# Kernel optimization log

Measured on AMD Instinct MI355X. Metric: run time of the kernel, lower is better.

Reference implementation:

```python
import math
import jax
import jax.numpy as jnp
from jax import lax

D_MODEL = 1024
BATCH = 16
SEQ = 4096
DEPTH = 4

GRID_W = 64
CTX_LEN = 256
EPS = 1e-6
ROPE_THETA = 10000.0
Q_BLOCK = 128

BRANCH_WIDTH = D_MODEL // 2
N_BRANCH = 3
DA_HEADS = 4
DA_V_DIM = BRANCH_WIDTH // DA_HEADS
DA_QK_DIM = DA_V_DIM // 2
POOL_WINDOWS = (2, 4, 8, 16)
POOL_GROUPS = 4
POOL_GROUP = BRANCH_WIDTH // POOL_GROUPS
WA_HEAD_DIM = 64
WA_HEADS = BRANCH_WIDTH // WA_HEAD_DIM
WA_KV_HEADS = 2
WA_GROUP = WA_HEADS // WA_KV_HEADS
WA_WINDOW = 128
WA_BLOCK = 128
D_FF = ((8 * D_MODEL + 3 * 256 - 1) // (3 * 256)) * 256
IN_SPLITS = (
    DA_HEADS * 2 * DA_QK_DIM,
    DA_HEADS * 2 * DA_QK_DIM,
    DA_HEADS * DA_V_DIM,
    BRANCH_WIDTH,
    WA_HEADS * WA_HEAD_DIM,
    WA_KV_HEADS * WA_HEAD_DIM,
    WA_KV_HEADS * WA_HEAD_DIM,
    N_BRANCH * D_MODEL,
)
IN_WIDTH = (3 * DA_HEADS * 2 * DA_QK_DIM - DA_HEADS * 2 * DA_QK_DIM + DA_HEADS * DA_V_DIM
            + BRANCH_WIDTH + WA_HEADS * WA_HEAD_DIM + 2 * WA_KV_HEADS * WA_HEAD_DIM
            + N_BRANCH * D_MODEL)


def rms_norm(x, g):
    xf = x.astype(jnp.float32)
    y = xf * lax.rsqrt(jnp.mean(xf * xf, axis=-1, keepdims=True) + EPS)
    return (y * g.astype(jnp.float32)).astype(x.dtype)


def modulate(x, g, shift, scale):
    return rms_norm(x, g) * (1 + scale) + shift


def axial_rope_tables(n, dim):
    rows = n // GRID_W
    row = jnp.repeat(jnp.arange(rows, dtype=jnp.float32), GRID_W)
    col = jnp.tile(jnp.arange(GRID_W, dtype=jnp.float32), rows)
    n_freq = dim // 4
    inv = ROPE_THETA ** (-jnp.arange(n_freq, dtype=jnp.float32) / n_freq)
    ang = jnp.concatenate([row[:, None] * inv, col[:, None] * inv], axis=-1)
    return jnp.cos(ang), jnp.sin(ang)


def apply_rope(x, cos, sin):
    shp = (cos.shape[0],) + (1,) * (x.ndim - 3) + (cos.shape[1],)
    cs = cos.reshape(shp).astype(x.dtype)
    sn = sin.reshape(shp).astype(x.dtype)
    x1 = x[..., 0::2]
    x2 = x[..., 1::2]
    return jnp.stack([x1 * cs - x2 * sn, x1 * sn + x2 * cs], axis=-1).reshape(x.shape)


def split_mixer_inputs(z):
    b, n = z.shape[:2]
    parts = []
    start = 0
    for w in IN_SPLITS:
        parts.append(z[..., start:start + w])
        start += w
    qa, ka, va, u, qw, kw, vw, gates = parts
    return (qa.reshape(b, n, DA_HEADS, 2, DA_QK_DIM),
            ka.reshape(b, n, DA_HEADS, 2, DA_QK_DIM),
            va.reshape(b, n, DA_HEADS, DA_V_DIM),
            u,
            qw.reshape(b, n, WA_HEADS, WA_HEAD_DIM),
            kw.reshape(b, n, WA_KV_HEADS, WA_HEAD_DIM),
            vw.reshape(b, n, WA_KV_HEADS, WA_HEAD_DIM),
            gates)


def diff_attention(q, k, v, lam, g_sub, lam_init):
    b, nq = q.shape[:2]
    nb = nq // Q_BLOCK
    qb = q.reshape((b, nb, Q_BLOCK) + q.shape[2:]).swapaxes(0, 1)
    scale = DA_QK_DIM ** -0.5

    def one(qblk):
        s = jnp.einsum('bqhsd,bkhsd->bhsqk', qblk, k).astype(jnp.float32) * scale
        p = jax.nn.softmax(s, axis=-1)
        a = p[:, :, 0] - lam * p[:, :, 1]
        return jnp.einsum('bhqk,bkhe->bqhe', a.astype(v.dtype), v)

    o = lax.map(one, qb).swapaxes(0, 1).reshape(b, nq, DA_HEADS, DA_V_DIM)
    o = rms_norm(o, g_sub) * (1 - lam_init)
    return o.reshape(b, nq, DA_HEADS * DA_V_DIM)


def multiscale_pool(u, w_pool, pool_scale):
    b, n, _ = u.shape
    uf = u.reshape(b, n, POOL_GROUPS, POOL_GROUP).astype(jnp.float32)
    csum = jnp.concatenate([jnp.zeros((b, 1, POOL_GROUPS, POOL_GROUP), jnp.float32),
                            lax.cumsum(uf, axis=1)], axis=1)
    w = jnp.array(POOL_WINDOWS, dtype=jnp.int32)
    t = jnp.arange(n, dtype=jnp.int32)[:, None]
    lo = jnp.clip(t - w // 2, 0, n)
    hi = jnp.clip(t + w - w // 2, 0, n)
    grp = jnp.arange(POOL_GROUPS)[None, :]
    wsum = csum[:, hi, grp] - csum[:, lo, grp]
    count = (hi - lo).astype(jnp.float32)[..., None]
    pooled = (wsum / count - uf).astype(u.dtype)
    y = jnp.einsum('bngc,gcd->bngd', pooled, w_pool).reshape(b, n, BRANCH_WIDTH)
    return y * pool_scale


def sink_softmax(s, sink):
    sk = sink.astype(jnp.float32)[:, :, None, None]
    m = jnp.maximum(jnp.max(s, axis=-1, keepdims=True), sk)
    e = jnp.exp(s - m)
    return e / (jnp.sum(e, axis=-1, keepdims=True) + jnp.exp(sk - m))


def window_sink_attention(q, k, v, kc, vc, sink):
    b, n = q.shape[:2]
    nb = n // WA_BLOCK
    pad = ((0, 0), (WA_BLOCK, WA_BLOCK), (0, 0), (0, 0))
    kp = jnp.pad(k, pad)
    vp = jnp.pad(v, pad)
    qb = q.reshape(b, nb, WA_BLOCK, WA_KV_HEADS, WA_GROUP, WA_HEAD_DIM).swapaxes(0, 1)
    sink_g = sink.reshape(WA_KV_HEADS, WA_GROUP)
    scale = WA_HEAD_DIM ** -0.5
    band = 3 * WA_BLOCK
    rel = jnp.arange(band)[None, :] - WA_BLOCK - jnp.arange(WA_BLOCK)[:, None]
    band_ok = jnp.abs(rel) <= WA_WINDOW

    def one(args):
        i, qblk = args
        kb = lax.dynamic_slice_in_dim(kp, i * WA_BLOCK, band, axis=1)
        vb = lax.dynamic_slice_in_dim(vp, i * WA_BLOCK, band, axis=1)
        kpos = (i - 1) * WA_BLOCK + jnp.arange(band)
        ok = band_ok & ((kpos >= 0) & (kpos < n))[None, :]
        s_band = jnp.einsum('bqkgd,bjkd->bkgqj', qblk, kb).astype(jnp.float32) * scale
        s_band = jnp.where(ok, s_band, -jnp.inf)
        s_ctx = jnp.einsum('bqkgd,bjkd->bkgqj', qblk, kc).astype(jnp.float32) * scale
        p = sink_softmax(jnp.concatenate([s_band, s_ctx], axis=-1), sink_g)
        vv = jnp.concatenate([vb, vc], axis=1)
        return jnp.einsum('bkgqj,bjkd->bqkgd', p.astype(v.dtype), vv)

    o = lax.map(one, (jnp.arange(nb, dtype=jnp.int32), qb))
    return o.swapaxes(0, 1).reshape(b, n, WA_HEADS * WA_HEAD_DIM)


def context_sink_attention(q, k, v, sink):
    b, n = q.shape[:2]
    qg = q.reshape(b, n, WA_KV_HEADS, WA_GROUP, WA_HEAD_DIM)
    s = jnp.einsum('bqkgd,bjkd->bkgqj', qg, k).astype(jnp.float32) * WA_HEAD_DIM ** -0.5
    p = sink_softmax(s, sink.reshape(WA_KV_HEADS, WA_GROUP))
    o = jnp.einsum('bkgqj,bjkd->bqkgd', p.astype(v.dtype), v)
    return o.reshape(b, n, WA_HEADS * WA_HEAD_DIM)


def merge_branches(ya, yb, yc, gates, w_branch, w_out):
    b, n = gates.shape[:2]
    g = jax.nn.sigmoid(gates.reshape(b, n, N_BRANCH, D_MODEL))
    m = (g[:, :, 0] * (ya @ w_branch[0]) + g[:, :, 1] * (yb @ w_branch[1])
         + g[:, :, 2] * (yc @ w_branch[2]))
    return m @ w_out


def swiglu(h, w_in, w_out):
    gate, up = jnp.split(h @ w_in, 2, axis=-1)
    return (jax.nn.silu(gate) * up) @ w_out


def setup_inputs(seed: int = 0) -> dict:
    key = jax.random.key(seed)
    ks = jax.random.split(key, 17)

    def nrm(k, shape, s):
        return jax.random.normal(k, shape, jnp.float32) * s

    return {
        'x': nrm(ks[0], (BATCH, SEQ, D_MODEL), 1.0),
        'c': nrm(ks[1], (BATCH, D_MODEL), 1.0),
        'ctx': nrm(ks[2], (BATCH, CTX_LEN, D_MODEL), 1.0),
        'c_ctx': nrm(ks[3], (D_MODEL,), 1.0),
        'w_ada': nrm(ks[4], (DEPTH, D_MODEL, 6 * D_MODEL), 0.5 * D_MODEL ** -0.5),
        'b_ada': nrm(ks[5], (DEPTH, 6 * D_MODEL), 0.02),
        'norm_g': 1.0 + nrm(ks[6], (DEPTH, 4, D_MODEL), 0.02),
        'w_in': nrm(ks[7], (DEPTH, D_MODEL, IN_WIDTH), D_MODEL ** -0.5),
        'da_lambda': nrm(ks[8], (DEPTH, 4, DA_QK_DIM), 0.1),
        'da_subln_g': 1.0 + nrm(ks[9], (DEPTH, DA_V_DIM), 0.02),
        'pool_w': nrm(ks[10], (DEPTH, POOL_GROUPS, POOL_GROUP, POOL_GROUP), POOL_GROUP ** -0.5),
        'pool_scale': 1.0 + nrm(ks[11], (DEPTH, BRANCH_WIDTH), 0.02),
        'wa_sink': nrm(ks[12], (DEPTH, WA_HEADS), 0.5),
        'w_branch': nrm(ks[13], (DEPTH, N_BRANCH, BRANCH_WIDTH, D_MODEL), BRANCH_WIDTH ** -0.5),
        'w_out': nrm(ks[14], (DEPTH, D_MODEL, D_MODEL), D_MODEL ** -0.5),
        'w_ffn_in': nrm(ks[15], (DEPTH, D_MODEL, 2 * D_FF), D_MODEL ** -0.5),
        'w_ffn_out': nrm(ks[16], (DEPTH, D_FF, D_MODEL), D_FF ** -0.5),
    }


def reference(x, c, ctx, c_ctx, w_ada, b_ada, norm_g, w_in, da_lambda, da_subln_g,
              pool_w, pool_scale, wa_sink, w_branch, w_out, w_ffn_in, w_ffn_out):
    n = x.shape[1]
    cos_a, sin_a = axial_rope_tables(n, DA_QK_DIM)
    cos_w, sin_w = axial_rope_tables(n, WA_HEAD_DIM)
    xc = ctx
    for l in range(DEPTH):
        mod_x = jnp.split((jax.nn.silu(c) @ w_ada[l] + b_ada[l])[:, None, :], 6, axis=-1)
        mod_c = jnp.split((jax.nn.silu(c_ctx) @ w_ada[l] + b_ada[l])[None, None, :], 6, axis=-1)
        lam_init = 0.8 - 0.6 * math.exp(-0.3 * l)
        lp = da_lambda[l].astype(jnp.float32)
        lam = jnp.exp(jnp.sum(lp[0] * lp[1])) - jnp.exp(jnp.sum(lp[2] * lp[3])) + lam_init

        hc = modulate(xc, norm_g[l, 0], mod_c[0], mod_c[1])
        qac, kac, vac, uc, qwc, kwc, vwc, gatec = split_mixer_inputs(hc @ w_in[l])

        h = modulate(x, norm_g[l, 0], mod_x[0], mod_x[1])
        qa, ka, va, u, qw, kw, vw, gate = split_mixer_inputs(h @ w_in[l])
        qa = apply_rope(qa, cos_a, sin_a)
        ka = apply_rope(ka, cos_a, sin_a)
        qw = apply_rope(qw, cos_w, sin_w)
        kw = apply_rope(kw, cos_w, sin_w)
        ya = diff_attention(qa, jnp.concatenate([ka, kac], axis=1),
                            jnp.concatenate([va, vac], axis=1), lam, da_subln_g[l], lam_init)
        yb = multiscale_pool(u, pool_w[l], pool_scale[l])
        yc = window_sink_attention(qw, kw, vw, kwc, vwc, wa_sink[l])
        mix = merge_branches(ya, yb, yc, gate, w_branch[l], w_out[l])
        x = x + mod_x[2] * rms_norm(mix, norm_g[l, 1])
        h2 = modulate(x, norm_g[l, 2], mod_x[3], mod_x[4])
        x = x + mod_x[5] * rms_norm(swiglu(h2, w_ffn_in[l], w_ffn_out[l]), norm_g[l, 3])

        if l < DEPTH - 1:
            yac = diff_attention(qac, kac, vac, lam, da_subln_g[l], lam_init)
            ybc = multiscale_pool(uc, pool_w[l], pool_scale[l])
            ycc = context_sink_attention(qwc, kwc, vwc, wa_sink[l])
            mixc = merge_branches(yac, ybc, ycc, gatec, w_branch[l], w_out[l])
            xc = xc + mod_c[2] * rms_norm(mixc, norm_g[l, 1])
            h2c = modulate(xc, norm_g[l, 2], mod_c[3], mod_c[4])
            xc = xc + mod_c[5] * rms_norm(swiglu(h2c, w_ffn_in[l], w_ffn_out[l]), norm_g[l, 3])
    return x
```

## Files before the change

kernel.hip:

```cpp
#include <hip/hip_runtime.h>
#include <hip/hip_cooperative_groups.h>
#include <cstdio>
#include <cstdint>
namespace cg = cooperative_groups;

#define LAS __attribute__((address_space(3)))
typedef unsigned short bf16_t;
typedef short bf16x8 __attribute__((ext_vector_type(8)));
typedef short s16x4 __attribute__((ext_vector_type(4)));
typedef float f32x4 __attribute__((ext_vector_type(4)));
typedef float f32x16 __attribute__((ext_vector_type(16)));
typedef unsigned u32x4 __attribute__((ext_vector_type(4)));
typedef unsigned u32x2 __attribute__((ext_vector_type(2)));
#define DI __device__ __forceinline__
#define GAS __attribute__((address_space(1)))

constexpr int NBATCH = 16, SEQ = 4096, CTXL = 256, NB = SEQ + CTXL  , ROWS = NBATCH * NB  ;
constexpr int DM = 1024, DEPTH = 4, INW = 5888, DFF = 2816, ZLD = INW, MODW = 6 * DM, NMOD = 17;
constexpr float EPS = 1e-6f;
constexpr int ZC_QA = 0, ZC_KA = 512, ZC_VA = 1024, ZC_U = 1536, ZC_QW = 2048, ZC_KW = 2560, ZC_VW = 2688, ZC_G = 2816, ZC_M = 1024, ZC_PL = 512;
constexpr size_t MiB = 1u << 20;
constexpr size_t WS_LAM = 0, WS_TAB = 4096, WS_BAR = 128 * 1024, WS_MOD = 1 * MiB, WS_ROPE = 3 * MiB, WS_SS = 4 * MiB, WS_WB = 9 * MiB, WS_XC = 42 * MiB, WS_H = 58 * MiB, WS_Z = 194 * MiB, WS_WB2 = 976 * MiB, WS_END = 1010 * MiB;
constexpr size_t WB_IN = 0, WB_BR = (size_t)INW * DM * 2, WB_O = WB_BR + (size_t)DM * 1536 * 2, WB_FI = WB_O + (size_t)DM * DM * 2, WB_FO = WB_FI + (size_t)2 * DFF * DM * 2, WB_END = WB_FO + (size_t)DM * DFF * 2;
static_assert(WS_WB + WB_END <= WS_XC && WS_H + (size_t)ROWS * DM * 2 <= WS_Z && WS_Z + (size_t)ROWS * ZLD * 2 <= WS_WB2 && WS_WB2 + WB_END <= WS_END, "ws map");
// ... 436 lines not shown
    for (int r = 0; r < 16; ++r) p1[r] = fmaf(p1[r], CL2, mnC);
#pragma unroll
    for (int r = 0; r < 16; ++r) p0[r] = __builtin_amdgcn_exp2f(p0[r]);
}
DI void finishSM(f32x16& p0, f32x16& p1, float alpha, float& l_reg, bf16x8& pa0, bf16x8& pa1, bf16x8& pa2, bf16x8& pa3) {
#pragma unroll
    for (int r = 0; r < 16; ++r) p1[r] = __builtin_amdgcn_exp2f(p1[r]);
    float ps = 0.f;
#pragma unroll
    for (int r = 0; r < 16; ++r) ps += p0[r];
#pragma unroll
    for (int r = 0; r < 16; ++r) ps += p1[r];
    { auto rr = __builtin_amdgcn_permlane32_swap(__float_as_uint(ps), __float_as_uint(ps), false, false); ps = __uint_as_float(rr[0]) + __uint_as_float(rr[1]); }
    l_reg = l_reg * alpha + ps;
#define ATT_PK4(P, BASE, OUT) do { unsigned a0 = cvtpk(P[BASE + 0], P[BASE + 1]), a1 = cvtpk(P[BASE + 2], P[BASE + 3]); \
    unsigned b0_ = cvtpk(P[BASE + 4], P[BASE + 5]), b1_ = cvtpk(P[BASE + 6], P[BASE + 7]); \
    auto r0 = __builtin_amdgcn_permlane32_swap(a0, b0_, false, false); auto r1 = __builtin_amdgcn_permlane32_swap(a1, b1_, false, false); \
    u32x4 w = {r0[0], r1[0], r0[1], r1[1]}; OUT = __builtin_bit_cast(bf16x8, w); } while (0)
    ATT_PK4(p0, 0, pa0); ATT_PK4(p0, 8, pa1); ATT_PK4(p1, 0, pa2); ATT_PK4(p1, 8, pa3);
#undef ATT_PK4
}
DI void qkt64(f32x16& p0, f32x16& p1, const LAS unsigned char* Kb, const bf16x8 (&qr)[4], int r32, int hi) {
#pragma unroll
    for (int r = 0; r < 16; ++r) { p0[r] = 0.f; p1[r] = 0.f; }
#pragma unroll
    for (int d0 = 0; d0 < 4; ++d0) { const int cb = d0 * 32 + hi * 16;
        const bf16x8 b0 = *(const LAS bf16x8*)(Kb + r32 * KROWB + cb), b1 = *(const LAS bf16x8*)(Kb + (32 + r32) * KROWB + cb);
        p0 = __builtin_amdgcn_mfma_f32_32x32x16_bf16(b0, qr[d0], p0, 0, 0, 0);
        p1 = __builtin_amdgcn_mfma_f32_32x32x16_bf16(b1, qr[d0], p1, 0, 0, 0); }
}
DI void pv128(f32x16 (&o)[4], int vb, bf16x8 pa0, bf16x8 pa1, bf16x8 pa2, bf16x8 pa3) {
    pv_one<128, 0>(o[0], vb, pa0, pa1, pa2, pa3); pv_one<128, 1>(o[1], vb, pa0, pa1, pa2, pa3); pv_one<128, 2>(o[2], vb, pa0, pa1, pa2, pa3); pv_one<128, 3>(o[3], vb, pa0, pa1, pa2, pa3);
}
struct PassDesc { const bf16_t* Zb; size_t qoff; int kcol, vcol, t0; };
struct PassRegs { bf16x8 qr[4]; bf16x8 ksE, v0E, v1E, ksO, v0O, v1O; };
DI void attn_pass_pipe(LAS unsigned char* lds, const PassDesc P, int NT, f32x16 (&o)[4], float& l_out, PassRegs& R, bool pre, bool has_next, const PassDesc N) {
    const bf16_t* __restrict__ Zb = P.Zb; const size_t qoff = P.qoff; const int kcol = P.kcol, vcol = P.vcol, t0 = P.t0;
    int tid_ = threadIdx.x; asm volatile("" : "+v"(tid_));
    const int tid = tid_, wid = tid >> 6, lane = tid & 63, r32 = lane & 31, hi = lane >> 5;
    LAS unsigned char* Kl = lds + L_K; LAS unsigned char* Vl = lds + L_V; LAS float* wsf = (LAS float*)(lds + L_WS) + wid * 64;
    bf16x8 (&qr)[4] = R.qr;
    if (!pre) {
#pragma unroll
        for (int d0 = 0; d0 < 4; ++d0) qr[d0] = *(const bf16x8*)(Zb + qoff + (size_t)r32 * ZLD + d0 * 16 + hi * 8);
    }
    const int krow_t = tid >> 3, kch = tid & 7;
    const bf16_t* kgp = Zb + (size_t)t0 * 64 * ZLD + (size_t)krow_t * ZLD + kcol + kch * 8; const int kl = krow_t * KROWB + kch * 16;
    const int sr = tid >> 4, sc = (tid & 15) * 8;
    const bf16_t* vgp0 = Zb + (size_t)t0 * 64 * ZLD + (size_t)sr * ZLD + vcol + sc; const bf16_t* vgp1 = vgp0 + (size_t)32 * ZLD;
    const int vl0 = v_st<128>(sr, sc), vl1 = v_st<128>(32 + sr, sc);
    const int vb0 = (int)(uintptr_t)Vl + v_rd_base(lane);
    constexpr size_t TSTEP = (size_t)64 * ZLD;
    bf16x8 &ksE = R.ksE, &v0E = R.v0E, &v1E = R.v1E, &ksO = R.ksO, &v0O = R.v0O, &v1O = R.v1O;
#define PP_LOADE(j) do { ksE = *(const bf16x8*)(kgp + (size_t)(j) * TSTEP); v0E = *(const bf16x8*)(vgp0 + (size_t)(j) * TSTEP); v1E = *(const bf16x8*)(vgp1 + (size_t)(j) * TSTEP); } while (0)
#define PP_LOADO(j) do { ksO = *(const bf16x8*)(kgp + (size_t)(j) * TSTEP); v0O = *(const bf16x8*)(vgp0 + (size_t)(j) * TSTEP); v1O = *(const bf16x8*)(vgp1 + (size_t)(j) * TSTEP); } while (0)
#define PP_WRITEE() do { *(LAS bf16x8*)(Kl + kl) = ksE; *(LAS bf16x8*)(Vl + vl0) = v0E; *(LAS bf16x8*)(Vl + vl1) = v1E; } while (0)
#define PP_WRITEO() do { *(LAS bf16x8*)(Kl + KBUF + kl) = ksO; *(LAS bf16x8*)(Vl + VBUF + vl0) = v0O; *(LAS bf16x8*)(Vl + VBUF + vl1) = v1O; } while (0)
#define PP_RESC(a) do { if (__any((a) < 1.f)) { if (hi == 0) wsf[r32] = (a); asm volatile("s_waitcnt lgkmcnt(0)" ::: "memory"); \
    _Pragma("unroll") for (int r = 0; r < 16; ++r) { const float a_ = wsf[crow(r, hi)]; _Pragma("unroll") for (int d = 0; d < 4; ++d) o[d][r] *= a_; } } } while (0)
#define PP_SB() __builtin_amdgcn_sched_barrier(0)
    float m_reg = -1e30f, l_reg = 0.f;
#pragma unroll
    for (int d = 0; d < 4; ++d)
#pragma unroll
        for (int r = 0; r < 16; ++r) o[d][r] = 0.f;
    f32x16 pA0, pA1, pB0, pB1; float mnA, mnB, alA, alB; bf16x8 pa0, pa1, pa2, pa3;
    if (__builtin_amdgcn_readfirstlane(wid) >= 4) __builtin_amdgcn_s_setprio(1);
    if (!pre) PP_LOADE(0);
    PP_WRITEE(); __syncthreads();
    qkt64(pA0, pA1, Kl, qr, r32, hi); partialSM(pA0, pA1, m_reg, mnA, alA);
    if (!pre) PP_LOADO(1);
    PP_LOADE(2);
    PP_WRITEO(); __syncthreads();
    for (int j = 1; j + 1 < NT; j += 2) {
        PP_SB(); qkt64(pB0, pB1, Kl + KBUF, qr, r32, hi);
        finishSM(pA0, pA1, alA, l_reg, pa0, pa1, pa2, pa3); PP_SB();
        PP_LOADO(j + 2); PP_SB();
        pv128(o, vb0, pa0, pa1, pa2, pa3); partialSM(pB0, pB1, m_reg, mnB, alB);
        __syncthreads(); PP_WRITEE();
        PP_RESC(alB); __syncthreads();
        PP_SB(); qkt64(pA0, pA1, Kl, qr, r32, hi);
        finishSM(pB0, pB1, alB, l_reg, pa0, pa1, pa2, pa3); PP_SB();
        if (j + 3 < NT) PP_LOADE(j + 3); PP_SB();
        pv128(o, vb0 + VBUF, pa0, pa1, pa2, pa3); partialSM(pA0, pA1, m_reg, mnA, alA);
        __syncthreads(); PP_WRITEO();
        PP_RESC(alA); __syncthreads();
    }
    PP_SB(); qkt64(pB0, pB1, Kl + KBUF, qr, r32, hi);
    finishSM(pA0, pA1, alA, l_reg, pa0, pa1, pa2, pa3); PP_SB();
    if (has_next) {
        const bf16_t* nk = N.Zb + (size_t)N.t0 * 64 * ZLD + (size_t)krow_t * ZLD + N.kcol + kch * 8;
        const bf16_t* nv0 = N.Zb + (size_t)N.t0 * 64 * ZLD + (size_t)sr * ZLD + N.vcol + sc; const bf16_t* nv1 = nv0 + (size_t)32 * ZLD;
#pragma unroll
        for (int d0 = 0; d0 < 4; ++d0) qr[d0] = *(const bf16x8*)(N.Zb + N.qoff + (size_t)r32 * ZLD + d0 * 16 + hi * 8);
        ksE = *(const bf16x8*)nk; v0E = *(const bf16x8*)nv0; v1E = *(const bf16x8*)nv1;
        ksO = *(const bf16x8*)(nk + TSTEP); v0O = *(const bf16x8*)(nv0 + TSTEP); v1O = *(const bf16x8*)(nv1 + TSTEP);
    }
    PP_SB();
    pv128(o, vb0, pa0, pa1, pa2, pa3); partialSM(pB0, pB1, m_reg, mnB, alB);
    __syncthreads(); PP_RESC(alB);
    finishSM(pB0, pB1, alB, l_reg, pa0, pa1, pa2, pa3); PP_SB();
    pv128(o, vb0 + VBUF, pa0, pa1, pa2, pa3);
    __builtin_amdgcn_s_setprio(0);
    __syncthreads();
    l_out = l_reg;
#undef PP_LOADE
#undef PP_LOADO
#undef PP_WRITEE
#undef PP_WRITEO
#undef PP_RESC
#undef PP_SB
}
DI void row_rcp(LAS unsigned char* lds, float l, float (&rli)[16]) {
    int tid_ = threadIdx.x; asm volatile("" : "+v"(tid_));
    const int tid = tid_, wid = tid >> 6, lane = tid & 63, r32 = lane & 31, hi = lane >> 5;
    LAS float* wsf = (LAS float*)(lds + L_WS) + wid * 64;
    if (hi == 0) wsf[32 + r32] = l;
    asm volatile("s_waitcnt lgkmcnt(0)" ::: "memory");
#pragma unroll
    for (int r = 0; r < 16; ++r) rli[r] = __builtin_amdgcn_rcpf(wsf[32 + crow(r, hi)]);
}
}

DI void transpose_item(const float* __restrict__ W, int N, bf16_t* WT, int ldt, int koff, int item, int nblk, bool ffnmap, LAS float* scr, int lane) {
    const int kb = item / nblk, nb = item % nblk, k0 = 64 * kb, n0 = 32 * nb;
#pragma unroll 8
    for (int i = 0; i < 32; ++i) { const int kk = 2 * i + (lane >> 5); scr[kk * 33 + (lane & 31)] = W[(size_t)(k0 + kk) * N + n0 + (lane & 31)]; }
    asm volatile("s_waitcnt lgkmcnt(0)" ::: "memory");
    const int c = lane & 7;
#pragma unroll
    for (int j = 0; j < 4; ++j) { const int n = (lane >> 3) + 8 * j; const LAS float* s = scr + (8 * c) * 33 + n;
// ... 7 lines not shown
DI void conv_weights(const Cx& a, int l, LAS unsigned char* lds, int tid, int gw, int NGW, int p_lo, int p_hi) {
    const int lane = tid & 63, wave = tid >> 6;
    LAS float* scr = (LAS float*)(lds + wave * 8704);
    unsigned char* wb = a.ws + wb_off(l);
    const float* w_in = a.inp(7) + (size_t)l * DM * INW; const float* w_br = a.inp(13) + (size_t)l * 3 * 512 * DM; const float* w_o = a.inp(14) + (size_t)l * DM * DM;
    const float* w_fi = a.inp(15) + (size_t)l * DM * 2 * DFF; const float* w_fo = a.inp(16) + (size_t)l * DFF * DM;
    constexpr int I_IN = (DM / 64) * (INW / 32), I_B = (512 / 64) * (DM / 32), I_O = (DM / 64) * (DM / 32), I_FI = (DM / 64) * (2 * DFF / 32), I_FO = (DFF / 64) * (DM / 32);
    constexpr int NITEMS = I_IN + 2 * I_B + I_O + I_FI + I_FO;
    const int np = p_hi - p_lo;
    for (int jt = gw; jt < (NITEMS / 8) * np; jt += NGW) {
        const int it = (jt / np) * 8 + p_lo + jt % np; int r = it;
        if (r < I_IN) { transpose_item(w_in, INW, (bf16_t*)(wb + WB_IN), DM, 0, r, INW / 32, false, scr, lane); continue; } r -= I_IN;
        if (r < I_B) { transpose_item(w_br, DM, (bf16_t*)(wb + WB_BR), 1536, 0, r, DM / 32, false, scr, lane); continue; } r -= I_B;
        if (r < I_B) { transpose_item(w_br + (size_t)2 * 512 * DM, DM, (bf16_t*)(wb + WB_BR), 1536, 1024, r, DM / 32, false, scr, lane); continue; } r -= I_B;
        if (r < I_O) { transpose_item(w_o, DM, (bf16_t*)(wb + WB_O), DM, 0, r, DM / 32, false, scr, lane); continue; } r -= I_O;
        if (r < I_FI) { transpose_item(w_fi, 2 * DFF, (bf16_t*)(wb + WB_FI), DM, 0, r, 2 * DFF / 32, true, scr, lane); continue; } r -= I_FI;
        transpose_item(w_fo, DM, (bf16_t*)(wb + WB_FO), DFF, 0, r, DM / 32, false, scr, lane);
    }
    const float* wp = a.inp(10) + (size_t)l * 4 * 128 * 128; const float* psc = a.inp(11) + (size_t)l * 512; const float* wb1 = w_br + (size_t)512 * DM;
    bf16_t* WbT = (bf16_t*)(wb + WB_BR);
    for (int jt = gw; jt < (512 * (DM / 64) / 8) * np; jt += NGW) { const int it = (jt / np) * 8 + p_lo + jt % np;
        const int kc = it >> 4, n = (it & 15) * 64 + lane, g = kc >> 7; const float* wrow = wp + (size_t)kc * 128; const float* pss = psc + g * 128; const float* wbc = wb1 + (size_t)(g * 128) * DM + n;
        float s0 = 0.f, s1 = 0.f, s2 = 0.f, s3 = 0.f;
#pragma unroll 4
        for (int d = 0; d < 128; d += 4) {
            s0 += wrow[d] * pss[d] * wbc[(size_t)d * DM]; s1 += wrow[d + 1] * pss[d + 1] * wbc[(size_t)(d + 1) * DM];
            s2 += wrow[d + 2] * pss[d + 2] * wbc[(size_t)(d + 2) * DM]; s3 += wrow[d + 3] * pss[d + 3] * wbc[(size_t)(d + 3) * DM]; }
        WbT[(size_t)n * 1536 + 512 + kc] = (bf16_t)f2bf((s0 + s1) + (s2 + s3));
    }
}

DI void rowpass(const Cx& a, int mode, int l, int tid, int gw, int NGW) {
    const int lane = tid & 63;
    const float* MOD = (const float*)(a.ws + WS_MOD); const float* SS = (const float*)(a.ws + WS_SS); bf16_t* H = (bf16_t*)(a.ws + WS_H); float* XC = (float*)(a.ws + WS_XC);
    const float* normg = a.inp(6); const float* xin = a.inp(0); const float* cin = a.inp(2);
    const int chunk = (ROWS + NGW - 1) / NGW; const int r0 = gw * chunk; const int r1 = (r0 + chunk < ROWS) ? r0 + chunk : ROWS;
    if (r0 >= r1) return;
    const bool last = (mode == 2 && l == DEPTH - 1);
    const bool skipc = (mode != 0 && l == DEPTH - 1);
    const int l2 = (mode == 2) ? l + 1 : l; const int k2 = (mode == 1) ? 2 : 0;
    f32x4 gnv[4], g2v[4], gtv[4], shv[4], scv[4];
#pragma unroll
    for (int j = 0; j < 4; ++j) { const int c = 4 * lane + 256 * j;
        gnv[j] = (mode == 0) ? (f32x4){0.f, 0.f, 0.f, 0.f} : *(const f32x4*)(normg + ((size_t)l * 4 + (mode == 1 ? 1 : 3)) * DM + c);
        g2v[j] = last ? (f32x4){0.f, 0.f, 0.f, 0.f} : *(const f32x4*)(normg + ((size_t)l2 * 4 + k2) * DM + c);
        gtv[j] = (f32x4){0.f, 0.f, 0.f, 0.f}; shv[j] = gtv[j]; scv[j] = gtv[j]; }
    int cur_mv = -1;
    f32x4 xc[4], xn[4]; u32x2 yc[4], yn[4]; float sc_ = 0.f, sn_ = 0.f;
#define RP_XPTR(row, P) do { const int b_ = (row) / NB, n_ = (row) - b_ * NB; P = (n_ < SEQ) ? a.out + ((size_t)b_ * SEQ + n_) * DM : XC + ((size_t)b_ * CTXL + (n_ - SEQ)) * DM; } while (0)
#define RP_LOAD(row, X, Y, S_) do { const int b_ = (row) / NB, n_ = (row) - b_ * NB; \
        const float* sp_ = (mode == 0) ? ((n_ < SEQ) ? xin + ((size_t)b_ * SEQ + n_) * DM : cin + ((size_t)b_ * CTXL + (n_ - SEQ)) * DM) \
                                       : ((n_ < SEQ) ? a.out + ((size_t)b_ * SEQ + n_) * DM : XC + ((size_t)b_ * CTXL + (n_ - SEQ)) * DM); \
        _Pragma("unroll") for (int j = 0; j < 4; ++j) { X[j] = *(const f32x4*)(sp_ + 4 * lane + 256 * j); if (mode != 0) Y[j] = *(const u32x2*)(H + (size_t)(row) * DM + 4 * lane + 256 * j); } \
        if (mode != 0) S_ = SS[(size_t)(row) * 16 + (lane & 15)]; } while (0)
    RP_LOAD(r0, xc, yc, sc_);
    for (int row = r0; row < r1; ++row) {
        if (row + 1 < r1) RP_LOAD(row + 1, xn, yn, sn_);
        const int b = row / NB, n = row - b * NB; const bool lat = n < SEQ; const int mv = lat ? b : 16;
        if (!(skipc && !lat)) {
            if (mv != cur_mv) { cur_mv = mv;
                const float* mb = MOD + ((size_t)l * NMOD + mv) * MODW; const float* mb2 = MOD + ((size_t)l2 * NMOD + mv) * MODW;
#pragma unroll
                for (int j = 0; j < 4; ++j) { const int c = 4 * lane + 256 * j;
                    if (mode != 0) gtv[j] = *(const f32x4*)(mb + (mode == 1 ? 2 * DM : 5 * DM) + c);
                    if (!last) { shv[j] = *(const f32x4*)(mb2 + (mode == 1 ? 3 * DM : 0) + c); scv[j] = *(const f32x4*)(mb2 + (mode == 1 ? 4 * DM : DM) + c); } } }
            float* xp; RP_XPTR(row, xp);
            f32x4 v[4];
            if (mode == 0) {
#pragma unroll
                for (int j = 0; j < 4; ++j) { v[j] = xc[j]; *(f32x4*)(xp + 4 * lane + 256 * j) = v[j]; }
            } else {
                float ss = sc_;
                ss += __shfl_xor(ss, 1); ss += __shfl_xor(ss, 2); ss += __shfl_xor(ss, 4); ss += __shfl_xor(ss, 8);
                const float rstd = rsqrtf(ss * (1.f / DM) + EPS);
#pragma unroll
                for (int j = 0; j < 4; ++j) { f32x4 y; y[0] = bflo(yc[j].x); y[1] = bfhi(yc[j].x); y[2] = bflo(yc[j].y); y[3] = bfhi(yc[j].y);
                    v[j] = xc[j] + gtv[j] * (y * rstd * gnv[j]);
                    *(f32x4*)(xp + 4 * lane + 256 * j) = v[j]; }
            }
            if (!last) {
                float s2 = 0.f;
#pragma unroll
                for (int j = 0; j < 4; ++j) s2 += (v[j][0] * v[j][0] + v[j][1] * v[j][1]) + (v[j][2] * v[j][2] + v[j][3] * v[j][3]);
                const float rinv = rsqrtf(wave_sum(s2) * (1.f / DM) + EPS);
#pragma unroll
                for (int j = 0; j < 4; ++j) { const f32x4 h = v[j] * rinv * g2v[j] * (1.f + scv[j]) + shv[j]; u32x2 w; w.x = pk2c(h[0], h[1]); w.y = pk2c(h[2], h[3]);
                    *(u32x2*)(H + (size_t)row * DM + 4 * lane + 256 * j) = w; }
            }
        }
#pragma unroll
        for (int j = 0; j < 4; ++j) { xc[j] = xn[j]; yc[j] = yn[j]; }
        sc_ = sn_;
    }
#undef RP_XPTR
#undef RP_LOAD
}

DI att::PassDesc da_desc(bf16_t* Z, int u, int N_DA_L, int wave, int s) {
    int b, h, qb;
    if (u < N_DA_L) { b = u >> 6; h = (u >> 4) & 3; qb = u & 15; } else { const int c = u - N_DA_L; b = c >> 2; h = c & 3; qb = 16; }
    att::PassDesc d; d.Zb = Z + (size_t)b * NB * ZLD; d.qoff = (size_t)(qb * 256 + wave * 32) * ZLD + ZC_QA + h * 128 + s * 64; d.kcol = ZC_KA + h * 128 + s * 64; d.vcol = ZC_VA + h * 128; d.t0 = (qb < 16) ? 0 : 64;
    return d;
}
DI void da_unit(const Cx& a, LAS unsigned char* lds, int l, int u, int N_DA_L, att::PassRegs& R, bool pre, int un) {
    int tid_ = threadIdx.x; asm volatile("" : "+v"(tid_));
    const int tid = tid_, lane = tid & 63, wave = tid >> 6, r32 = lane & 31, hi = lane >> 5;
    bf16_t* Z = (bf16_t*)(a.ws + WS_Z); bf16_t* H = (bf16_t*)(a.ws + WS_H);
    const float lam = ((const float*)(a.ws + WS_LAM))[l]; const float lam_init = 0.8f - 0.6f * expf(-0.3f * (float)l);
    int b, h, qb;
    if (u < N_DA_L) { b = u >> 6; h = (u >> 4) & 3; qb = u & 15; } else { const int c = u - N_DA_L; b = c >> 2; h = c & 3; qb = 16; }
    const int q0 = qb * 256 + wave * 32; const int NT = (qb < 16) ? 68 : 4;
    const att::PassDesc d0 = da_desc(Z, u, N_DA_L, wave, 0), d1 = da_desc(Z, u, N_DA_L, wave, 1), dn = da_desc(Z, un >= 0 ? un : u, N_DA_L, wave, 0);
    float* stash = (float*)((unsigned char*)H + ((size_t)a.bx * 256 + wave * 32) * (DM * 2) + 1024);
    f32x16 o[4]; float lsum; float rli[16];
    att::attn_pass_pipe(lds, d0, NT, o, lsum, R, pre, true, d1);
    att::row_rcp(lds, lsum, rli);
#pragma unroll
    for (int r = 0; r < 16; ++r)
#pragma unroll
        for (int d = 0; d < 4; ++d) stash[att::crow(r, hi) * 512 + d * 32 + r32] = o[d][r] * rli[r];
    att::attn_pass_pipe(lds, d1, NT, o, lsum, R, true, un >= 0, dn);
    att::row_rcp(lds, lsum, rli);
    const float* gsub = a.inp(9) + l * 128; const float g0 = gsub[r32], g1 = gsub[32 + r32], g2 = gsub[64 + r32], g3 = gsub[96 + r32]; const float post = 1.f - lam_init;
#pragma unroll
    for (int r = 0; r < 16; ++r) { const int rr = att::crow(r, hi); float v[4]; float sq = 0.f;
#pragma unroll
        for (int d = 0; d < 4; ++d) { v[d] = stash[rr * 512 + d * 32 + r32] - lam * (o[d][r] * rli[r]); sq += v[d] * v[d]; }
        sq += __shfl_xor(sq, 1); sq += __shfl_xor(sq, 2); sq += __shfl_xor(sq, 4); sq += __shfl_xor(sq, 8); sq += __shfl_xor(sq, 16);
        const float rn = rsqrtf(sq * (1.f / 128.f) + EPS) * post;
        bf16_t* op = Z + ((size_t)b * NB + q0 + rr) * ZLD + ZC_QA + h * 128 + r32;
        op[0] = (bf16_t)f2bf(v[0] * rn * g0); op[32] = (bf16_t)f2bf(v[1] * rn * g1); op[64] = (bf16_t)f2bf(v[2] * rn * g2); op[96] = (bf16_t)f2bf(v[3] * rn * g3); }
}
DI void wa_unit(const Cx& a, LAS unsigned char* lds, int l, int c, int NJ) {
    int tid_ = threadIdx.x; asm volatile("" : "+v"(tid_));
    const int tid = tid_, lane = tid & 63, wave = tid >> 6, r32 = lane & 31, hi = lane >> 5;
    bf16_t* Z = (bf16_t*)(a.ws + WS_Z);
    const int b = c / (2 * NJ), rem = c - b * (2 * NJ), kvh = rem / NJ, jq = rem - kvh * NJ;
    const bf16_t* Zb = Z + (size_t)b * NB * ZLD;
    const int head = kvh * 4 + (wave >> 1), q0 = jq * 64 + (wave & 1) * 32;
    att::TileList tl; tl.a0 = 64; tl.na = 4;
    if (jq < 64) { const int lo = jq - 2 < 0 ? 0 : jq - 2, hi_t = jq + 2 > 63 ? 63 : jq + 2; tl.b0 = lo; tl.nb = hi_t - lo + 1; } else { tl.b0 = 0; tl.nb = 0; }
    const float sink = a.inp(12)[l * 8 + head];
    f32x16 o[2]; float lsum; float rli[16];
    att::attn_pass<64, true>(lds, Zb, (size_t)q0 * ZLD + ZC_QW + head * 64, ZC_KW + kvh * 64, ZC_VW + kvh * 64, tl, jq, q0, sink * (1.f / att::SCALE), 1.f, o, lsum);
    att::row_rcp(lds, lsum, rli);
#pragma unroll
    for (int r = 0; r < 16; ++r) { bf16_t* op = Z + ((size_t)b * NB + q0 + att::crow(r, hi)) * ZLD + ZC_QW + head * 64 + r32;
        op[0] = (bf16_t)f2bf(o[0][r] * rli[r]); op[32] = (bf16_t)f2bf(o[1][r] * rli[r]); }
}
DI void pool_rows(const Cx& a, int l, int tid, int gw, int NGW) {
    const int lane = tid & 63;
    bf16_t* Z = (bf16_t*)(a.ws + WS_Z);
    const int chunk = (ROWS + NGW - 1) / NGW; const int r0 = gw * chunk; const int r1 = (r0 + chunk < ROWS) ? r0 + chunk : ROWS;
    if (r0 >= r1) return;
// ... 61 lines not shown
        const float* wa = wada + (size_t)l * DM * MODW + col;
        float acc[NMOD];
#pragma unroll
        for (int v = 0; v < NMOD; ++v) acc[v] = 0.f;
        for (int k = wave * 128; k < wave * 128 + 128; k += 4) {
            const float w0 = wa[(size_t)k * MODW], w1 = wa[(size_t)(k + 1) * MODW], w2 = wa[(size_t)(k + 2) * MODW], w3 = wa[(size_t)(k + 3) * MODW];
#pragma unroll
            for (int v = 0; v < NMOD; ++v) { const f32x4 s = *(const LAS f32x4*)(sl + v * DM + k); acc[v] += (s[0] * w0 + s[1] * w1) + (s[2] * w2 + s[3] * w3); }
        }
#pragma unroll
        for (int v = 0; v < NMOD; ++v) red[(wave * NMOD + v) * 64 + lane] = acc[v];
        __syncthreads();
        for (int i = tid; i < NMOD * 64; i += 512) { const int v = i >> 6, ln = i & 63; float s = bada[(size_t)l * MODW + cb * 64 + ln];
#pragma unroll
            for (int w = 0; w < 8; ++w) s += red[(w * NMOD + v) * 64 + ln];
            MOD[((size_t)l * NMOD + v) * MODW + cb * 64 + ln] = s; }
        __syncthreads();
    }
    __syncthreads();
    for (int i = gtid; i < SEQ * 32; i += NGT) { const int n = i >> 5, f = i & 31; const float pos = (f < 16) ? (float)(n >> 6) : (float)(n & 63);
        const float inv = exp2f(-(float)(f & 15) * (13.287712379549449f / 16.f)); const float ang = pos * inv; ROPE[2 * i] = __cosf(ang); ROPE[2 * i + 1] = __sinf(ang); }
    if (bx == 0 && tid < DEPTH) { const float* lp = a.inp(8) + tid * 256; float s01 = 0.f, s23 = 0.f;
        for (int i = 0; i < 64; ++i) { s01 += lp[i] * lp[64 + i]; s23 += lp[128 + i] * lp[192 + i]; }
        LAM[tid] = __expf(s01) - __expf(s23) + (0.8f - 0.6f * __expf(-0.3f * (float)tid)); }
    conv_weights(a, 0, lds, tid, gw, NGW, 0, 8);
}
DI void phase_rows(const Cx& a, int mode, int l) { int tid_ = threadIdx.x; asm volatile("" : "+v"(tid_)); rowpass(a, mode, l, tid_, a.vcu * 8 + (tid_ >> 6), a.G * 8); }
DI void phase_conv(const Cx& a, int l, LAS unsigned char* lds, int p_lo, int p_hi) { int tid_ = threadIdx.x; asm volatile("" : "+v"(tid_));
    const int first = (a.G == 256) ? 64 : 0; if (a.bx < first) return;
    conv_weights(a, l, lds, tid_, (a.bx - first) * 8 + (tid_ >> 6), (a.G - first) * 8, p_lo, p_hi); }
DI void phase_attn(const Cx& a, LAS unsigned char* lds, int l) {
    constexpr int N_DA_L = NBATCH * 4 * 16, N_DA = NBATCH * 4 * 17, N_WA = NBATCH * 2 * 68;
    const bool lastl = (l == DEPTH - 1);
    { att::PassRegs R; bool pre = false; const int nu = lastl ? N_DA_L : N_DA;
      for (int u = a.vcu; u < nu; u += a.G) { const int un = (u + a.G < nu) ? u + a.G : -1; da_unit(a, lds, l, u, N_DA_L, R, pre, un); pre = (un >= 0); } }
    const int NJ = lastl ? 64 : 68;
    for (int u = a.vcu; u < NBATCH * 2 * NJ; u += a.G) wa_unit(a, lds, l, u, NJ);
}
DI void phase_pool(const Cx& a, int l) { int tid_ = threadIdx.x; asm volatile("" : "+v"(tid_)); pool_rows(a, l, tid_, a.vcu * 8 + (tid_ >> 6), a.G * 8); }
DI void phase_g1(const Cx& a, LAS unsigned char* lds, int l) {
    pg8::SchedPlain S; S.skipctx = false; S.T.init(ROWS / 256, INW / 256, a.G, a.bx); S.A = (const char*)(a.ws + WS_H); S.lda2 = DM * 2; S.B = (const char*)(a.ws + wb_off(l) + WB_IN); S.ldb2 = DM * 2;
    { int tid_ = threadIdx.x; asm volatile("" : "+v"(tid_)); const float* R = (const float*)(a.ws + WS_ROPE); LAS float* T = (LAS float*)(lds + 131072 + 1024);
      for (int e = tid_; e < 64 * 16; e += 512) { const int pos = e >> 4, f = e & 15; T[2 * e] = R[((size_t)pos * 32 + 16 + f) * 2]; T[2 * e + 1] = R[((size_t)pos * 32 + 16 + f) * 2 + 1]; }
      __syncthreads(); }
    pg8::EpiIn E{(bf16_t*)(a.ws + WS_Z), (const LAS float*)(lds + 131072 + 1024)}; pg8::gemm_phase(lds, DM * 2, DM * 2, DM / 64, S, E); }
DI void phase_g2(const Cx& a, LAS unsigned char* lds, int l) {
    pg8::SchedMerge S; S.skipctx = (l == DEPTH - 1); S.T.init(S.skipctx ? 256 : ROWS / 256, DM / 256, a.G, a.bx); S.Z = (const char*)(a.ws + WS_Z); S.H = (const char*)(a.ws + WS_H); S.Wb = (const char*)(a.ws + wb_off(l) + WB_BR);
    pg8::EpiMerge E{(bf16_t*)(a.ws + WS_Z)}; pg8::gemm_phase(lds, ZLD * 2, 1536 * 2, 512 / 64, S, E); }
DI void phase_g3(const Cx& a, LAS unsigned char* lds, int l) {
    pg8::SchedPlain S; S.skipctx = (l == DEPTH - 1); S.T.init(S.skipctx ? 256 : ROWS / 256, DM / 256, a.G, a.bx); S.A = (const char*)(a.ws + WS_Z + ZC_M * 2); S.lda2 = ZLD * 2; S.B = (const char*)(a.ws + wb_off(l) + WB_O); S.ldb2 = DM * 2;
    pg8::EpiOut E{(bf16_t*)(a.ws + WS_H), (float*)(a.ws + WS_SS)}; pg8::gemm_phase(lds, ZLD * 2, DM * 2, DM / 64, S, E); }
DI void phase_g4(const Cx& a, LAS unsigned char* lds, int l) {
    pg8::SchedPlain S; S.skipctx = (l == DEPTH - 1); S.T.init(S.skipctx ? 256 : ROWS / 256, 2 * DFF / 256, a.G, a.bx); S.A = (const char*)(a.ws + WS_H); S.lda2 = DM * 2; S.B = (const char*)(a.ws + wb_off(l) + WB_FI); S.ldb2 = DM * 2;
    pg8::EpiFfn E{(bf16_t*)(a.ws + WS_Z)}; pg8::gemm_phase(lds, DM * 2, DM * 2, DM / 64, S, E); }
DI void phase_g5(const Cx& a, LAS unsigned char* lds, int l) {
    pg8::SchedPlain S; S.skipctx = (l == DEPTH - 1); S.T.init(S.skipctx ? 256 : ROWS / 256, DM / 256, a.G, a.bx); S.T.rev = true; S.A = (const char*)(a.ws + WS_Z); S.lda2 = DFF * 2; S.B = (const char*)(a.ws + wb_off(l) + WB_FO); S.ldb2 = DFF * 2;
    pg8::EpiOut E{(bf16_t*)(a.ws + WS_H), (float*)(a.ws + WS_SS)}; pg8::gemm_phase(lds, DFF * 2, DFF * 2, DFF / 64, S, E); }

#ifndef PHM
#define PHM 0xFFFF
#endif
__global__ void __launch_bounds__(512, 2) fwd_kernel(Args a0) {
    extern __shared__ __attribute__((aligned(16))) unsigned char lds_raw[];
    LAS unsigned char* lds = (LAS unsigned char*)lds_raw;
    cg::grid_group grid = cg::this_grid();
    if (threadIdx.x == 0) {
        const float** t = (const float**)(a0.ws + WS_TAB) + blockIdx.x * 32;
        t[0] = a0.in[0]; t[1] = a0.in[1]; t[2] = a0.in[2]; t[3] = a0.in[3]; t[4] = a0.in[4]; t[5] = a0.in[5]; t[6] = a0.in[6]; t[7] = a0.in[7]; t[8] = a0.in[8];
// ... 58 lines not shown
```

Before: 15.84 ms.

## Store residual stream in bf16 and drop cross-pass attention prefetch

```diff
diff --git a/kernel.hip b/kernel.hip
--- a/kernel.hip
+++ b/kernel.hip
@@ -492,18 +492,13 @@
 DI void pv128(f32x16 (&o)[4], int vb, bf16x8 pa0, bf16x8 pa1, bf16x8 pa2, bf16x8 pa3) {
     pv_one<128, 0>(o[0], vb, pa0, pa1, pa2, pa3); pv_one<128, 1>(o[1], vb, pa0, pa1, pa2, pa3); pv_one<128, 2>(o[2], vb, pa0, pa1, pa2, pa3); pv_one<128, 3>(o[3], vb, pa0, pa1, pa2, pa3);
 }
-struct PassDesc { const bf16_t* Zb; size_t qoff; int kcol, vcol, t0; };
-struct PassRegs { bf16x8 qr[4]; bf16x8 ksE, v0E, v1E, ksO, v0O, v1O; };
-DI void attn_pass_pipe(LAS unsigned char* lds, const PassDesc P, int NT, f32x16 (&o)[4], float& l_out, PassRegs& R, bool pre, bool has_next, const PassDesc N) {
-    const bf16_t* __restrict__ Zb = P.Zb; const size_t qoff = P.qoff; const int kcol = P.kcol, vcol = P.vcol, t0 = P.t0;
+DI void attn_pass_pipe(LAS unsigned char* lds, const bf16_t* __restrict__ Zb, size_t qoff, int kcol, int vcol, int t0, int NT, f32x16 (&o)[4], float& l_out) {
     int tid_ = threadIdx.x; asm volatile("" : "+v"(tid_));
     const int tid = tid_, wid = tid >> 6, lane = tid & 63, r32 = lane & 31, hi = lane >> 5;
     LAS unsigned char* Kl = lds + L_K; LAS unsigned char* Vl = lds + L_V; LAS float* wsf = (LAS float*)(lds + L_WS) + wid * 64;
-    bf16x8 (&qr)[4] = R.qr;
-    if (!pre) {
-#pragma unroll
-        for (int d0 = 0; d0 < 4; ++d0) qr[d0] = *(const bf16x8*)(Zb + qoff + (size_t)r32 * ZLD + d0 * 16 + hi * 8);
-    }
+    bf16x8 qr[4];
+#pragma unroll
+    for (int d0 = 0; d0 < 4; ++d0) qr[d0] = *(const bf16x8*)(Zb + qoff + (size_t)r32 * ZLD + d0 * 16 + hi * 8);
     const int krow_t = tid >> 3, kch = tid & 7;
     const bf16_t* kgp = Zb + (size_t)t0 * 64 * ZLD + (size_t)krow_t * ZLD + kcol + kch * 8; const int kl = krow_t * KROWB + kch * 16;
     const int sr = tid >> 4, sc = (tid & 15) * 8;
@@ -511,7 +506,7 @@
     const int vl0 = v_st<128>(sr, sc), vl1 = v_st<128>(32 + sr, sc);
     const int vb0 = (int)(uintptr_t)Vl + v_rd_base(lane);
     constexpr size_t TSTEP = (size_t)64 * ZLD;
-    bf16x8 &ksE = R.ksE, &v0E = R.v0E, &v1E = R.v1E, &ksO = R.ksO, &v0O = R.v0O, &v1O = R.v1O;
+    bf16x8 ksE, v0E, v1E, ksO, v0O, v1O;
 #define PP_LOADE(j) do { ksE = *(const bf16x8*)(kgp + (size_t)(j) * TSTEP); v0E = *(const bf16x8*)(vgp0 + (size_t)(j) * TSTEP); v1E = *(const bf16x8*)(vgp1 + (size_t)(j) * TSTEP); } while (0)
 #define PP_LOADO(j) do { ksO = *(const bf16x8*)(kgp + (size_t)(j) * TSTEP); v0O = *(const bf16x8*)(vgp0 + (size_t)(j) * TSTEP); v1O = *(const bf16x8*)(vgp1 + (size_t)(j) * TSTEP); } while (0)
 #define PP_WRITEE() do { *(LAS bf16x8*)(Kl + kl) = ksE; *(LAS bf16x8*)(Vl + vl0) = v0E; *(LAS bf16x8*)(Vl + vl1) = v1E; } while (0)
@@ -526,11 +521,9 @@
         for (int r = 0; r < 16; ++r) o[d][r] = 0.f;
     f32x16 pA0, pA1, pB0, pB1; float mnA, mnB, alA, alB; bf16x8 pa0, pa1, pa2, pa3;
     if (__builtin_amdgcn_readfirstlane(wid) >= 4) __builtin_amdgcn_s_setprio(1);
-    if (!pre) PP_LOADE(0);
-    PP_WRITEE(); __syncthreads();
+    PP_LOADE(0); PP_WRITEE(); __syncthreads();
     qkt64(pA0, pA1, Kl, qr, r32, hi); partialSM(pA0, pA1, m_reg, mnA, alA);
-    if (!pre) PP_LOADO(1);
-    PP_LOADE(2);
+    PP_LOADO(1); PP_LOADE(2);
     PP_WRITEO(); __syncthreads();
     for (int j = 1; j + 1 < NT; j += 2) {
         PP_SB(); qkt64(pB0, pB1, Kl + KBUF, qr, r32, hi);
@@ -548,15 +541,6 @@
     }
     PP_SB(); qkt64(pB0, pB1, Kl + KBUF, qr, r32, hi);
     finishSM(pA0, pA1, alA, l_reg, pa0, pa1, pa2, pa3); PP_SB();
-    if (has_next) {
-        const bf16_t* nk = N.Zb + (size_t)N.t0 * 64 * ZLD + (size_t)krow_t * ZLD + N.kcol + kch * 8;
-        const bf16_t* nv0 = N.Zb + (size_t)N.t0 * 64 * ZLD + (size_t)sr * ZLD + N.vcol + sc; const bf16_t* nv1 = nv0 + (size_t)32 * ZLD;
-#pragma unroll
-        for (int d0 = 0; d0 < 4; ++d0) qr[d0] = *(const bf16x8*)(N.Zb + N.qoff + (size_t)r32 * ZLD + d0 * 16 + hi * 8);
-        ksE = *(const bf16x8*)nk; v0E = *(const bf16x8*)nv0; v1E = *(const bf16x8*)nv1;
-        ksO = *(const bf16x8*)(nk + TSTEP); v0O = *(const bf16x8*)(nv0 + TSTEP); v1O = *(const bf16x8*)(nv1 + TSTEP);
-    }
-    PP_SB();
     pv128(o, vb0, pa0, pa1, pa2, pa3); partialSM(pB0, pB1, m_reg, mnB, alB);
     __syncthreads(); PP_RESC(alB);
     finishSM(pB0, pB1, alB, l_reg, pa0, pa1, pa2, pa3); PP_SB();
@@ -630,12 +614,14 @@
 
 DI void rowpass(const Cx& a, int mode, int l, int tid, int gw, int NGW) {
     const int lane = tid & 63;
-    const float* MOD = (const float*)(a.ws + WS_MOD); const float* SS = (const float*)(a.ws + WS_SS); bf16_t* H = (bf16_t*)(a.ws + WS_H); float* XC = (float*)(a.ws + WS_XC);
+    const float* MOD = (const float*)(a.ws + WS_MOD); const float* SS = (const float*)(a.ws + WS_SS); bf16_t* H = (bf16_t*)(a.ws + WS_H);
+    bf16_t* XL = (bf16_t*)a.out; bf16_t* XCb = (bf16_t*)(a.ws + WS_XC); bf16_t* XA = (bf16_t*)(a.ws + WS_Z + 400 * MiB);
     const float* normg = a.inp(6); const float* xin = a.inp(0); const float* cin = a.inp(2);
     const int chunk = (ROWS + NGW - 1) / NGW; const int r0 = gw * chunk; const int r1 = (r0 + chunk < ROWS) ? r0 + chunk : ROWS;
     if (r0 >= r1) return;
-    const bool last = (mode == 2 && l == DEPTH - 1);
-    const bool skipc = (mode != 0 && l == DEPTH - 1);
+    const bool lastl = (l == DEPTH - 1);
+    const bool last = (mode == 2 && lastl);
+    const bool skipc = (mode != 0 && lastl);
     const int l2 = (mode == 2) ? l + 1 : l; const int k2 = (mode == 1) ? 2 : 0;
     f32x4 gnv[4], g2v[4], gtv[4], shv[4], scv[4];
 #pragma unroll
@@ -644,16 +630,18 @@
         g2v[j] = last ? (f32x4){0.f, 0.f, 0.f, 0.f} : *(const f32x4*)(normg + ((size_t)l2 * 4 + k2) * DM + c);
         gtv[j] = (f32x4){0.f, 0.f, 0.f, 0.f}; shv[j] = gtv[j]; scv[j] = gtv[j]; }
     int cur_mv = -1;
-    f32x4 xc[4], xn[4]; u32x2 yc[4], yn[4]; float sc_ = 0.f, sn_ = 0.f;
-#define RP_XPTR(row, P) do { const int b_ = (row) / NB, n_ = (row) - b_ * NB; P = (n_ < SEQ) ? a.out + ((size_t)b_ * SEQ + n_) * DM : XC + ((size_t)b_ * CTXL + (n_ - SEQ)) * DM; } while (0)
-#define RP_LOAD(row, X, Y, S_) do { const int b_ = (row) / NB, n_ = (row) - b_ * NB; \
-        const float* sp_ = (mode == 0) ? ((n_ < SEQ) ? xin + ((size_t)b_ * SEQ + n_) * DM : cin + ((size_t)b_ * CTXL + (n_ - SEQ)) * DM) \
-                                       : ((n_ < SEQ) ? a.out + ((size_t)b_ * SEQ + n_) * DM : XC + ((size_t)b_ * CTXL + (n_ - SEQ)) * DM); \
-        _Pragma("unroll") for (int j = 0; j < 4; ++j) { X[j] = *(const f32x4*)(sp_ + 4 * lane + 256 * j); if (mode != 0) Y[j] = *(const u32x2*)(H + (size_t)(row) * DM + 4 * lane + 256 * j); } \
-        if (mode != 0) S_ = SS[(size_t)(row) * 16 + (lane & 15)]; } while (0)
-    RP_LOAD(r0, xc, yc, sc_);
+    f32x4 xfc[4], xfn[4]; u32x2 xbc[4], xbn[4]; u32x2 yc[4], yn[4]; float sc_ = 0.f, sn_ = 0.f;
+#define RP_XSRC(b_, n_) ((n_) < SEQ ? ((mode == 2 && lastl) ? XA : XL) + ((size_t)(b_) * SEQ + (n_)) * DM : XCb + ((size_t)(b_) * CTXL + ((n_) - SEQ)) * DM)
+#define RP_XDST(b_, n_) ((n_) < SEQ ? ((mode == 1 && lastl) ? XA : XL) + ((size_t)(b_) * SEQ + (n_)) * DM : XCb + ((size_t)(b_) * CTXL + ((n_) - SEQ)) * DM)
+#define RP_LOAD(row, XF, XB, Y, S_) do { const int b_ = (row) / NB, n_ = (row) - b_ * NB; \
+        if (mode == 0) { const float* sp_ = (n_ < SEQ) ? xin + ((size_t)b_ * SEQ + n_) * DM : cin + ((size_t)b_ * CTXL + (n_ - SEQ)) * DM; \
+            _Pragma("unroll") for (int j = 0; j < 4; ++j) XF[j] = *(const f32x4*)(sp_ + 4 * lane + 256 * j); } \
+        else { const bf16_t* sp_ = RP_XSRC(b_, n_); \
+            _Pragma("unroll") for (int j = 0; j < 4; ++j) { XB[j] = *(const u32x2*)(sp_ + 4 * lane + 256 * j); Y[j] = *(const u32x2*)(H + (size_t)(row) * DM + 4 * lane + 256 * j); } \
+            S_ = SS[(size_t)(row) * 16 + (lane & 15)]; } } while (0)
+    RP_LOAD(r0, xfc, xbc, yc, sc_);
     for (int row = r0; row < r1; ++row) {
-        if (row + 1 < r1) RP_LOAD(row + 1, xn, yn, sn_);
+        if (row + 1 < r1) RP_LOAD(row + 1, xfn, xbn, yn, sn_);
         const int b = row / NB, n = row - b * NB; const bool lat = n < SEQ; const int mv = lat ? b : 16;
         if (!(skipc && !lat)) {
             if (mv != cur_mv) { cur_mv = mv;
@@ -662,21 +650,27 @@
                 for (int j = 0; j < 4; ++j) { const int c = 4 * lane + 256 * j;
                     if (mode != 0) gtv[j] = *(const f32x4*)(mb + (mode == 1 ? 2 * DM : 5 * DM) + c);
                     if (!last) { shv[j] = *(const f32x4*)(mb2 + (mode == 1 ? 3 * DM : 0) + c); scv[j] = *(const f32x4*)(mb2 + (mode == 1 ? 4 * DM : DM) + c); } } }
-            float* xp; RP_XPTR(row, xp);
             f32x4 v[4];
             if (mode == 0) {
 #pragma unroll
-                for (int j = 0; j < 4; ++j) { v[j] = xc[j]; *(f32x4*)(xp + 4 * lane + 256 * j) = v[j]; }
+                for (int j = 0; j < 4; ++j) v[j] = xfc[j];
             } else {
                 float ss = sc_;
                 ss += __shfl_xor(ss, 1); ss += __shfl_xor(ss, 2); ss += __shfl_xor(ss, 4); ss += __shfl_xor(ss, 8);
                 const float rstd = rsqrtf(ss * (1.f / DM) + EPS);
 #pragma unroll
-                for (int j = 0; j < 4; ++j) { f32x4 y; y[0] = bflo(yc[j].x); y[1] = bfhi(yc[j].x); y[2] = bflo(yc[j].y); y[3] = bfhi(yc[j].y);
-                    v[j] = xc[j] + gtv[j] * (y * rstd * gnv[j]);
-                    *(f32x4*)(xp + 4 * lane + 256 * j) = v[j]; }
+                for (int j = 0; j < 4; ++j) { f32x4 y, x; y[0] = bflo(yc[j].x); y[1] = bfhi(yc[j].x); y[2] = bflo(yc[j].y); y[3] = bfhi(yc[j].y);
+                    x[0] = bflo(xbc[j].x); x[1] = bfhi(xbc[j].x); x[2] = bflo(xbc[j].y); x[3] = bfhi(xbc[j].y);
+                    v[j] = x + gtv[j] * (y * rstd * gnv[j]); }
             }
-            if (!last) {
+            if (last) {
+                float* op = a.out + ((size_t)b * SEQ + n) * DM;
+#pragma unroll
+                for (int j = 0; j < 4; ++j) *(f32x4*)(op + 4 * lane + 256 * j) = v[j];
+            } else {
+                bf16_t* xp = RP_XDST(b, n);
+#pragma unroll
+                for (int j = 0; j < 4; ++j) { u32x2 w; w.x = pk2c(v[j][0], v[j][1]); w.y = pk2c(v[j][2], v[j][3]); *(u32x2*)(xp + 4 * lane + 256 * j) = w; }
                 float s2 = 0.f;
 #pragma unroll
                 for (int j = 0; j < 4; ++j) s2 += (v[j][0] * v[j][0] + v[j][1] * v[j][1]) + (v[j][2] * v[j][2] + v[j][3] * v[j][3]);
@@ -687,37 +681,33 @@
             }
         }
 #pragma unroll
-        for (int j = 0; j < 4; ++j) { xc[j] = xn[j]; yc[j] = yn[j]; }
+        for (int j = 0; j < 4; ++j) { xfc[j] = xfn[j]; xbc[j] = xbn[j]; yc[j] = yn[j]; }
         sc_ = sn_;
     }
-#undef RP_XPTR
+#undef RP_XSRC
+#undef RP_XDST
 #undef RP_LOAD
 }
 
-DI att::PassDesc da_desc(bf16_t* Z, int u, int N_DA_L, int wave, int s) {
-    int b, h, qb;
-    if (u < N_DA_L) { b = u >> 6; h = (u >> 4) & 3; qb = u & 15; } else { const int c = u - N_DA_L; b = c >> 2; h = c & 3; qb = 16; }
-    att::PassDesc d; d.Zb = Z + (size_t)b * NB * ZLD; d.qoff = (size_t)(qb * 256 + wave * 32) * ZLD + ZC_QA + h * 128 + s * 64; d.kcol = ZC_KA + h * 128 + s * 64; d.vcol = ZC_VA + h * 128; d.t0 = (qb < 16) ? 0 : 64;
-    return d;
-}
-DI void da_unit(const Cx& a, LAS unsigned char* lds, int l, int u, int N_DA_L, att::PassRegs& R, bool pre, int un) {
+DI void da_unit(const Cx& a, LAS unsigned char* lds, int l, int u, int N_DA_L) {
     int tid_ = threadIdx.x; asm volatile("" : "+v"(tid_));
     const int tid = tid_, lane = tid & 63, wave = tid >> 6, r32 = lane & 31, hi = lane >> 5;
     bf16_t* Z = (bf16_t*)(a.ws + WS_Z); bf16_t* H = (bf16_t*)(a.ws + WS_H);
     const float lam = ((const float*)(a.ws + WS_LAM))[l]; const float lam_init = 0.8f - 0.6f * expf(-0.3f * (float)l);
     int b, h, qb;
     if (u < N_DA_L) { b = u >> 6; h = (u >> 4) & 3; qb = u & 15; } else { const int c = u - N_DA_L; b = c >> 2; h = c & 3; qb = 16; }
-    const int q0 = qb * 256 + wave * 32; const int NT = (qb < 16) ? 68 : 4;
-    const att::PassDesc d0 = da_desc(Z, u, N_DA_L, wave, 0), d1 = da_desc(Z, u, N_DA_L, wave, 1), dn = da_desc(Z, un >= 0 ? un : u, N_DA_L, wave, 0);
+    const bf16_t* Zb = Z + (size_t)b * NB * ZLD;
+    const int q0 = qb * 256 + wave * 32;
+    att::TileList tl; tl.a0 = (qb < 16) ? 0 : 64; tl.na = (qb < 16) ? 68 : 4; tl.b0 = 0; tl.nb = 0;
     float* stash = (float*)((unsigned char*)H + ((size_t)a.bx * 256 + wave * 32) * (DM * 2) + 1024);
     f32x16 o[4]; float lsum; float rli[16];
-    att::attn_pass_pipe(lds, d0, NT, o, lsum, R, pre, true, d1);
+    att::attn_pass_pipe(lds, Zb, (size_t)q0 * ZLD + ZC_QA + h * 128, ZC_KA + h * 128, ZC_VA + h * 128, tl.a0, tl.na, o, lsum);
     att::row_rcp(lds, lsum, rli);
 #pragma unroll
     for (int r = 0; r < 16; ++r)
 #pragma unroll
         for (int d = 0; d < 4; ++d) stash[att::crow(r, hi) * 512 + d * 32 + r32] = o[d][r] * rli[r];
-    att::attn_pass_pipe(lds, d1, NT, o, lsum, R, true, un >= 0, dn);
+    att::attn_pass_pipe(lds, Zb, (size_t)q0 * ZLD + ZC_QA + h * 128 + 64, ZC_KA + h * 128 + 64, ZC_VA + h * 128, tl.a0, tl.na, o, lsum);
     att::row_rcp(lds, lsum, rli);
     const float* gsub = a.inp(9) + l * 128; const float g0 = gsub[r32], g1 = gsub[32 + r32], g2 = gsub[64 + r32], g3 = gsub[96 + r32]; const float post = 1.f - lam_init;
 #pragma unroll
@@ -845,8 +835,7 @@
 DI void phase_attn(const Cx& a, LAS unsigned char* lds, int l) {
     constexpr int N_DA_L = NBATCH * 4 * 16, N_DA = NBATCH * 4 * 17, N_WA = NBATCH * 2 * 68;
     const bool lastl = (l == DEPTH - 1);
-    { att::PassRegs R; bool pre = false; const int nu = lastl ? N_DA_L : N_DA;
-      for (int u = a.vcu; u < nu; u += a.G) { const int un = (u + a.G < nu) ? u + a.G : -1; da_unit(a, lds, l, u, N_DA_L, R, pre, un); pre = (un >= 0); } }
+    for (int u = a.vcu; u < (lastl ? N_DA_L : N_DA); u += a.G) da_unit(a, lds, l, u, N_DA_L);
     const int NJ = lastl ? 64 : 68;
     for (int u = a.vcu; u < NBATCH * 2 * NJ; u += a.G) wa_unit(a, lds, l, u, NJ);
 }
```

Measured after the change: 15.51 ms. -2.1%, faster.
